# Optimization experiments

Hardware: AMD Instinct MI355X
Metric: run time of the kernel (lower is better)

Reference implementation:

```python
"""Hybrid decoder trunk: DEPTH macaron layers with parallel head-group token mixing.

Each layer:
  x = x + 0.5 * SwiGLU_1(RMSNorm(x))
  h = RMSNorm(x)
  z = h @ W_in  -> [q | k | v | conv_B | conv_C | conv_h] (one combined projection)
  attention group: sliding-window (128) GQA with per-head learned sinks and ALiBi
  conv group:      B * depthwise_causal_conv3(C * h_conv)
  x = x + concat([attn_out, conv_out]) @ W_out
  x = x + 0.5 * SwiGLU_2(RMSNorm(x))
Final RMSNorm.

Input  x: (BATCH, SEQ, D_MODEL) float32
Output y: (BATCH, SEQ, D_MODEL)
"""
import math
import jax, jax.numpy as jnp
from jax import lax

D_MODEL = 1024
BATCH = 4
SEQ = 8192
DEPTH = 2

HEAD_DIM = 64
N_Q_HEADS = 8
N_KV_HEADS = 2
GQA_GROUP = N_Q_HEADS // N_KV_HEADS
ATTN_WIDTH = N_Q_HEADS * HEAD_DIM
KV_WIDTH = N_KV_HEADS * HEAD_DIM
N_CONV_GROUPS = 8
CONV_WIDTH = N_CONV_GROUPS * HEAD_DIM
MIX_WIDTH = ATTN_WIDTH + CONV_WIDTH
CONV_K = 3
WINDOW = 128
BLOCK = 128
D_FF = 2816
NORM_EPS = 1e-6

Q_END = ATTN_WIDTH
K_END = Q_END + KV_WIDTH
V_END = K_END + KV_WIDTH
CB_END = V_END + CONV_WIDTH
CC_END = CB_END + CONV_WIDTH
CH_END = CC_END + CONV_WIDTH
IN_WIDTH = CH_END


def rms_norm(x, gain):
    xf = x.astype(jnp.float32)
    inv = lax.rsqrt(jnp.mean(xf * xf, axis=-1, keepdims=True) + NORM_EPS)
    return (xf * inv).astype(x.dtype) * gain


def swiglu(h, w_gate, w_up, w_down):
    return (jax.nn.silu(h @ w_gate) * (h @ w_up)) @ w_down


def alibi_slopes(n_heads):
    return jnp.exp2(-8.0 * jnp.arange(1, n_heads + 1, dtype=jnp.float32) / n_heads)


def short_conv(b_gate, c_gate, h_conv, conv_w):
    u = c_gate * h_conv
    w = conv_w.astype(u.dtype)[:, None, :]
    y = lax.conv_general_dilated(
        u, w, window_strides=(1,), padding=[(CONV_K - 1, 0)],
        dimension_numbers=("NWC", "WIO", "NWC"), feature_group_count=CONV_WIDTH)
    return b_gate * y


def sliding_window_attention(q, k, v, sink):
    bsz, seq = q.shape[0], q.shape[1]
    nb = seq // BLOCK
    qb = q.reshape(bsz, nb, BLOCK, N_KV_HEADS, GQA_GROUP, HEAD_DIM)
    kb = k.reshape(bsz, nb, BLOCK, N_KV_HEADS, HEAD_DIM)
    vb = v.reshape(bsz, nb, BLOCK, N_KV_HEADS, HEAD_DIM)
    pad = ((0, 0), (1, 0), (0, 0), (0, 0), (0, 0))
    k_band = jnp.concatenate([jnp.pad(kb, pad)[:, :-1], kb], axis=2)
    v_band = jnp.concatenate([jnp.pad(vb, pad)[:, :-1], vb], axis=2)

    scale = 1.0 / math.sqrt(HEAD_DIM)
    scores = jnp.einsum("bnqkgd,bnskd->bnkgqs", qb, k_band).astype(jnp.float32) * scale

    qi = jnp.arange(BLOCK)[:, None]
    kj = jnp.arange(2 * BLOCK)[None, :]
    dist = qi + BLOCK - kj
    in_window = (dist >= 0) & (dist < WINDOW)
    blk = jnp.arange(nb)[:, None, None]
    mask = in_window[None] & ((blk > 0) | (kj[None] >= BLOCK))

    slopes = alibi_slopes(N_Q_HEADS).reshape(N_KV_HEADS, GQA_GROUP)
    bias = -slopes[:, :, None, None] * dist.astype(jnp.float32)[None, None]
    scores = scores + bias[None, None]
    mask_b = mask[None, :, None, None]
    scores = jnp.where(mask_b, scores, -jnp.inf)

    sink_l = sink.astype(jnp.float32).reshape(1, 1, N_KV_HEADS, GQA_GROUP, 1, 1)
    m = jnp.maximum(jnp.max(scores, axis=-1, keepdims=True), sink_l)
    p = jnp.where(mask_b, jnp.exp(scores - m), 0.0)
    denom = jnp.sum(p, axis=-1, keepdims=True) + jnp.exp(sink_l - m)
    probs = (p / denom).astype(v.dtype)
    out = jnp.einsum("bnkgqs,bnskd->bnqkgd", probs, v_band)
    return out.reshape(bsz, seq, ATTN_WIDTH)


def setup_inputs(seed: int = 0) -> dict:
    key = jax.random.key(seed)
    ks = jax.random.split(key, 20)
    f32 = jnp.float32

    def w(k, shape, fan_in):
        return jax.random.normal(k, shape, f32) * (fan_in ** -0.5)

    def gain(k, shape):
        return 1.0 + 0.05 * jax.random.normal(k, shape, f32)

    return {
        "x": jax.random.normal(ks[0], (BATCH, SEQ, D_MODEL), f32),
        "ffn1_norm": gain(ks[1], (DEPTH, D_MODEL)),
        "ffn1_wg": w(ks[2], (DEPTH, D_MODEL, D_FF), D_MODEL),
        "ffn1_wu": w(ks[3], (DEPTH, D_MODEL, D_FF), D_MODEL),
        "ffn1_wd": w(ks[4], (DEPTH, D_FF, D_MODEL), D_FF),
        "mix_norm": gain(ks[5], (DEPTH, D_MODEL)),
        "w_in": w(ks[6], (DEPTH, D_MODEL, IN_WIDTH), D_MODEL),
        "conv_w": w(ks[7], (DEPTH, CONV_K, CONV_WIDTH), CONV_K),
        "attn_sink": 0.5 * jax.random.normal(ks[8], (DEPTH, N_Q_HEADS), f32),
        "w_out": w(ks[9], (DEPTH, MIX_WIDTH, D_MODEL), MIX_WIDTH),
        "ffn2_norm": gain(ks[10], (DEPTH, D_MODEL)),
        "ffn2_wg": w(ks[11], (DEPTH, D_MODEL, D_FF), D_MODEL),
        "ffn2_wu": w(ks[12], (DEPTH, D_MODEL, D_FF), D_MODEL),
        "ffn2_wd": w(ks[13], (DEPTH, D_FF, D_MODEL), D_FF),
        "final_norm": gain(ks[14], (D_MODEL,)),
    }


def reference(x, ffn1_norm, ffn1_wg, ffn1_wu, ffn1_wd, mix_norm, w_in, conv_w,
              attn_sink, w_out, ffn2_norm, ffn2_wg, ffn2_wu, ffn2_wd, final_norm):
    bsz, seq, _ = x.shape
    for l in range(DEPTH):
        x = x + 0.5 * swiglu(rms_norm(x, ffn1_norm[l]), ffn1_wg[l], ffn1_wu[l], ffn1_wd[l])

        h = rms_norm(x, mix_norm[l])
        z = h @ w_in[l]
        q = z[..., :Q_END].reshape(bsz, seq, N_Q_HEADS, HEAD_DIM)
        k = z[..., Q_END:K_END].reshape(bsz, seq, N_KV_HEADS, HEAD_DIM)
        v = z[..., K_END:V_END].reshape(bsz, seq, N_KV_HEADS, HEAD_DIM)
        attn_out = sliding_window_attention(q, k, v, attn_sink[l])
        conv_out = short_conv(z[..., V_END:CB_END], z[..., CB_END:CC_END],
                              z[..., CC_END:CH_END], conv_w[l])
        x = x + jnp.concatenate([attn_out, conv_out], axis=-1) @ w_out[l]

        x = x + 0.5 * swiglu(rms_norm(x, ffn2_norm[l]), ffn2_wg[l], ffn2_wu[l], ffn2_wd[l])
    return rms_norm(x, final_norm)
```

## Files before the change

kernel.hip:

```cpp
#include <hip/hip_runtime.h>
#include <hip/hip_cooperative_groups.h>
#include <cstdio>
#include <cstdint>
#include <cmath>
namespace cg = cooperative_groups;
namespace pg8 {
#define PG8_LAS __attribute__((address_space(3)))
typedef unsigned short bf16_t;
typedef short bf16x8 __attribute__((ext_vector_type(8)));
typedef float f32x4 __attribute__((ext_vector_type(4)));
typedef unsigned u32x4 __attribute__((ext_vector_type(4)));
constexpr int BM = 256, BK = 64, HALF = 128, HTB = HALF * BK * 2  , STAGE_BYTES = 8 * HTB, NXCD = 8, WGM = 8;

__host__ __device__ __forceinline__ int lds_byte(int r, int c) { const int st = (r >> 4) * 2 + (c >> 5), rr = r & 15, cc = c & 31, ob = rr * 64 + cc * 2; return st * 1024 + (ob ^ (((ob >> 9) & 1) << 5)); }
__host__ __device__ __forceinline__ void stage_rc(int b, int& R, int& C) { const int st = b / 1024, sb = b % 1024, swz = sb ^ (((sb >> 9) & 1) << 5); R = (st >> 1) * 16 + swz / 64; C = (st & 1) * 32 + (swz % 64) / 2; }
__host__ __device__ __forceinline__ int perm32(int rho) { const int n = rho >> 4, i = rho & 15; return 8 * (i >> 2) + 4 * n + (i & 3); }

struct Unit { int pm, pn; };
struct Gemm { const bf16_t* A; const bf16_t* Bt; int M, N, K; };

struct StaticOrder {
    int nM, nN, nwg, G, c;
    __host__ __device__ void init(int M, int N, int G_, int c_) { nM = M / BM; nN = N / BM; nwg = nM * nN; G = G_; c = c_; }
    __host__ __device__ bool next(int i, Unit& u) const {
        const long L = (long)i * G + c; if (L >= nwg) return false;
        int wgid = (int)L; { const int q = nwg / NXCD, r = nwg % NXCD, xcd = wgid % NXCD, off = wgid / NXCD; wgid = (xcd < r ? xcd * (q + 1) : r * (q + 1) + (xcd - r) * q) + off; }
        const int nig = WGM * nN, gid = wgid / nig, fm = gid * WGM, gsz = (nM - fm) < WGM ? (nM - fm) : WGM;
        u.pm = fm + ((wgid % nig) % gsz); u.pn = (wgid % nig) / gsz; return true;
    }
    __device__ __forceinline__ void a_ready(const Unit&) const {}
    __device__ __forceinline__ void done(const Unit&) const {}
};

__device__ __forceinline__ unsigned cvt_pk_bf16(float lo, float hi) { unsigned r; asm volatile("v_cvt_pk_bf16_f32 %0, %1, %2" : "=v"(r) : "v"(lo), "v"(hi)); return r; }
typedef float f32x2z __attribute__((ext_vector_type(2)));
__device__ __forceinline__ f32x4 zero4() { f32x2z lo, hi; asm volatile("v_pk_mov_b32 %0, 0, 0" : "=v"(lo)); asm volatile("v_pk_mov_b32 %0, 0, 0" : "=v"(hi)); return (f32x4){lo[0], lo[1], hi[0], hi[1]}; }
typedef unsigned u32x2 __attribute__((ext_vector_type(2)));
constexpr float RMS_EPS = 1e-6f, INV_D = 1.0f / 1024.0f;
__device__ __forceinline__ float silu_mul(float g, float u) { return g * __builtin_amdgcn_rcpf(1.0f + __builtin_amdgcn_exp2f(g * -1.44269504089f)) * u; }
struct NoCvt { __device__ __forceinline__ void load(int) {} __device__ __forceinline__ void mid() {} __device__ __forceinline__ void finish() {} };
template <class Cvt> struct EpiSwiglu {
    static constexpr bool PERM = true, AFTER_DRAIN = false;
    static constexpr bool NEEDS_SCALE = true;
    bf16_t* O; int ldc; const float* rowss; Cvt cvt0;
    __device__ __forceinline__ void operator()(const f32x4 (&acc)[2][2][4][2], const Unit& u, int wr, int wc, int fr, int fq, const PG8_LAS float* stab, int ui) const {
        Cvt cvt = cvt0; cvt.load(ui);
        const int row0 = u.pm * BM + wr * 64 + fr, col0 = u.pn * HALF + wc * 32 + 8 * fq;
#pragma unroll
        for (int ai = 0; ai < 2; ++ai) {
#pragma unroll
            for (int m = 0; m < 4; ++m) { const int row = row0 + ai * HALF + m * 16; const float s = stab ? stab[wr * 64 + fr + ai * HALF + m * 16] : __builtin_amdgcn_rsqf(rowss[row] * INV_D + RMS_EPS);
                const float c = s * -1.44269504089f, is2 = __builtin_amdgcn_rcpf(s * s); f32x4 o[2];
#pragma unroll
                for (int n = 0; n < 2; ++n) { const f32x4 g = acc[ai][0][m][n], uu = acc[ai][1][m][n]; const f32x4 t = g * c; f32x4 e;
                    e[0] = __builtin_amdgcn_exp2f(t[0]); e[1] = __builtin_amdgcn_exp2f(t[1]); e[2] = __builtin_amdgcn_exp2f(t[2]); e[3] = __builtin_amdgcn_exp2f(t[3]);
                    const f32x4 d = e * is2 + is2; f32x4 r; r[0] = __builtin_amdgcn_rcpf(d[0]); r[1] = __builtin_amdgcn_rcpf(d[1]); r[2] = __builtin_amdgcn_rcpf(d[2]); r[3] = __builtin_amdgcn_rcpf(d[3]);
                    o[n] = (g * uu) * r; }
                u32x4 w; w.x = cvt_pk_bf16(o[0][0], o[0][1]); w.y = cvt_pk_bf16(o[0][2], o[0][3]); w.z = cvt_pk_bf16(o[1][0], o[1][1]); w.w = cvt_pk_bf16(o[1][2], o[1][3]);
                *(u32x4*)(O + (size_t)row * ldc + col0) = w; asm volatile("" ::: "memory"); }
            if (ai == 0) cvt.mid(); }
        cvt.finish();
    }
};
struct EpiRowScale {
    static constexpr bool PERM = true, AFTER_DRAIN = false;
    static constexpr bool NEEDS_SCALE = true;
    bf16_t* O; int ldc; const float* rowss;
    __device__ __forceinline__ void operator()(const f32x4 (&acc)[2][2][4][2], const Unit& u, int wr, int wc, int fr, int fq, const PG8_LAS float* stab, int ui) const {
        const int row0 = u.pm * BM + wr * 64 + fr, col0 = u.pn * BM + wc * 32 + 8 * fq;
#pragma unroll
        for (int ai = 0; ai < 2; ++ai)
#pragma unroll
            for (int m = 0; m < 4; ++m) { const int row = row0 + ai * HALF + m * 16; const float s = stab ? stab[wr * 64 + fr + ai * HALF + m * 16] : __builtin_amdgcn_rsqf(rowss[row] * INV_D + RMS_EPS);
#pragma unroll
                for (int bj = 0; bj < 2; ++bj) { const f32x4 v0 = acc[ai][bj][m][0] * s, v1 = acc[ai][bj][m][1] * s;
                    u32x4 w; w.x = cvt_pk_bf16(v0[0], v0[1]); w.y = cvt_pk_bf16(v0[2], v0[3]); w.z = cvt_pk_bf16(v1[0], v1[1]); w.w = cvt_pk_bf16(v1[2], v1[3]);
                    *(u32x4*)(O + (size_t)row * ldc + col0 + bj * HALF) = w; } asm volatile("" ::: "memory"); }
    }
};
struct EpiResid {
    static constexpr bool PERM = true, AFTER_DRAIN = false;
    static constexpr bool NEEDS_SCALE = false;
    bf16_t* xb; float* rowss_out; float alpha;
    __device__ __forceinline__ void operator()(const f32x4 (&acc)[2][2][4][2], const Unit& u, int wr, int wc, int fr, int fq, const PG8_LAS float*, int) const {
        const int row0 = u.pm * BM + wr * 64 + fr, col0 = u.pn * BM + wc * 32 + 8 * fq;
        bf16_t* p0 = xb + (size_t)row0 * 1024 + col0;
        u32x4 pre[2][4][2];
#pragma unroll
        for (int ai = 0; ai < 2; ++ai)
#pragma unroll
            for (int m = 0; m < 4; ++m)
#pragma unroll
                for (int bj = 0; bj < 2; ++bj) pre[ai][m][bj] = *(const u32x4*)(p0 + (size_t)(ai * HALF + m * 16) * 1024 + bj * HALF);
        asm volatile("" ::: "memory");
#pragma unroll
        for (int ai = 0; ai < 2; ++ai)
#pragma unroll
            for (int m = 0; m < 4; ++m) { f32x4 ssv = {0.f, 0.f, 0.f, 0.f};
#pragma unroll
                for (int bj = 0; bj < 2; ++bj) { const u32x4 b = pre[ai][m][bj];
                    f32x4 b0, b1; b0[0] = __uint_as_float(b.x << 16); b0[1] = __uint_as_float(b.x & 0xffff0000u); b0[2] = __uint_as_float(b.y << 16); b0[3] = __uint_as_float(b.y & 0xffff0000u);
                    b1[0] = __uint_as_float(b.z << 16); b1[1] = __uint_as_float(b.z & 0xffff0000u); b1[2] = __uint_as_float(b.w << 16); b1[3] = __uint_as_float(b.w & 0xffff0000u);
                    const f32x4 o0 = acc[ai][bj][m][0] * alpha + b0, o1 = acc[ai][bj][m][1] * alpha + b1;
                    ssv = o0 * o0 + ssv; ssv = o1 * o1 + ssv;
                    u32x4 w; w.x = cvt_pk_bf16(o0[0], o0[1]); w.y = cvt_pk_bf16(o0[2], o0[3]); w.z = cvt_pk_bf16(o1[0], o1[1]); w.w = cvt_pk_bf16(o1[2], o1[3]);
                    *(u32x4*)(p0 + (size_t)(ai * HALF + m * 16) * 1024 + bj * HALF) = w; }
                float ss = (ssv[0] + ssv[1]) + (ssv[2] + ssv[3]);
                ss += __shfl_xor(ss, 16); ss += __shfl_xor(ss, 32);
                if (fq == 0) unsafeAtomicAdd(rowss_out + row0 + ai * HALF + m * 16, ss); }
    }
};
template <class Epi, class Sched, bool ALIGN_EPI = false, bool SP2 = false>
__device__ __forceinline__ void gemm_phase(PG8_LAS unsigned char* lds, const Gemm g, const Sched& S, const Epi& E) {
    int tid_ = threadIdx.x; asm volatile("" : "+v"(tid_));
    const int tid = tid_, wid = __builtin_amdgcn_readfirstlane(tid >> 6), lane = tid & 63, wr = wid >> 2, wc = wid & 3, fr = lane & 15, fq = lane >> 4;
    const int K = g.K, nt = K / BK;
    PG8_LAS float* const stab = (PG8_LAS float*)(lds + STAGE_BYTES + 1024);
    unsigned voffA[2], voffB[2];
#pragma unroll
    for (int i = 0; i < 2; ++i) { int R, C; stage_rc(tid * 16 + i * 8192, R, C); const int Rb = Epi::PERM ? ((R & ~31) + perm32(R & 31)) : R;
        voffA[i] = (unsigned)(R * K + C) * 2u; voffB[i] = (unsigned)(Rb * K + C) * 2u; }
    const size_t kstep = (size_t)(BK * 2);
    const size_t hstep = (size_t)HALF * K * 2;
    const size_t tstep = 2 * hstep;
    const unsigned ldsw = (unsigned)wid * 1024u;
    const int aoff = lds_byte(wr * 64 + fr, fq * 8), boff = lds_byte(wc * 32 + fr, fq * 8);
#define PG8_SA(b, h) (((b) * 2 + (h)) * HTB)
#define PG8_SB(b, h) ((4 + (b) * 2 + (h)) * HTB)
#define PG8_STAGE(bufoff, gbase, voff) do { _Pragma("unroll") for (int _i = 0; _i < 2; ++_i) \
        __builtin_amdgcn_global_load_lds((const unsigned*)((const char*)(gbase) + (voff)[_i]), (PG8_LAS unsigned*)(lds + (bufoff) + ldsw + _i * 8192), 16, 0, 0); } while (0)
#define PG8_LDA(dst, b, h) do { _Pragma("unroll") for (int m = 0; m < 4; ++m) _Pragma("unroll") for (int k = 0; k < 2; ++k) dst[m][k] = *(const PG8_LAS bf16x8*)(lds + PG8_SA(b, h) + aoff + m * 2048 + k * 1024); } while (0)
#define PG8_LDB(dst, b, h) do { _Pragma("unroll") for (int n = 0; n < 2; ++n) _Pragma("unroll") for (int k = 0; k < 2; ++k) dst[n][k] = *(const PG8_LAS bf16x8*)(lds + PG8_SB(b, h) + boff + n * 2048 + k * 1024); } while (0)
#define PG8_MMA(ai, bj, At, Bt) do { __builtin_amdgcn_s_setprio(1); _Pragma("unroll") for (int m = 0; m < 4; ++m) _Pragma("unroll") for (int n = 0; n < 2; ++n) _Pragma("unroll") for (int k = 0; k < 2; ++k) \
        acc[ai][bj][m][n] = __builtin_amdgcn_mfma_f32_16x16x32_bf16(Bt[n][k], At[m][k], acc[ai][bj][m][n], 0, 0, 0); __builtin_amdgcn_s_setprio(0); } while (0)
#define PG8_WAIT_V(n) asm volatile("s_waitcnt vmcnt(" #n ")" ::: "memory")
#define PG8_WAIT_L(n) asm volatile("s_waitcnt lgkmcnt(" #n ")" ::: "memory")
#define PG8_BAR __builtin_amdgcn_s_barrier()
#define PG8_SCHED __builtin_amdgcn_sched_barrier(0)
    Unit cur, nxt; int ui = 0;
    if (!S.next(0, cur)) return;
    f32x4 acc[2][2][4][2];
#pragma unroll
    for (int a = 0; a < 2; ++a)
#pragma unroll
        for (int b = 0; b < 2; ++b)
#pragma unroll
            for (int m = 0; m < 4; ++m)
#pragma unroll
                for (int n = 0; n < 2; ++n) acc[a][b][m][n] = zero4();
    bf16x8 At[4][2], B0[2][2], B1[2][2];
    const char* cA = (const char*)g.A + (size_t)cur.pm * tstep; const char* cB = (const char*)g.Bt + (size_t)cur.pn * tstep;
    S.a_ready(cur);
    if constexpr (SP2) {
        PG8_STAGE(PG8_SB(0, 0), cB, voffB); PG8_STAGE(PG8_SB(0, 1), cB + hstep, voffB); PG8_STAGE(PG8_SA(0, 0), cA, voffA); PG8_STAGE(PG8_SA(0, 1), cA + hstep, voffA);
        if constexpr (Epi::NEEDS_SCALE) { Unit tu;
        for (int i = 0; i < 12 && S.next(i, tu); ++i) if (tid < 256) stab[i * 256 + tid] = __builtin_amdgcn_rsqf(E.rowss[tu.pm * BM + tid] * INV_D + RMS_EPS);
// ... 38 lines not shown
            PG8_LDA(At, 0, 1); PG8_STAGE(PG8_SA(0, 0), a2, voffA);
            PG8_BAR; PG8_WAIT_L(0); PG8_MMA(1, 0, At, B0); PG8_BAR; PG8_SCHED;
            PG8_STAGE(PG8_SB(0, 1), b2 + hstep, voffB);
            PG8_WAIT_V(6); PG8_BAR; PG8_MMA(1, 1, At, B1); PG8_BAR;
            PG8_LDB(B0, 1, 0); PG8_SCHED; PG8_LDA(At, 1, 0); PG8_STAGE(PG8_SA(0, 1), a2 + hstep, voffA);
            PG8_WAIT_L(8); PG8_BAR; PG8_WAIT_L(0); PG8_MMA(0, 0, At, B0); PG8_BAR; PG8_SCHED;
            PG8_LDB(B1, 1, 1); PG8_STAGE(PG8_SB(1, 0), b3, voffB);
            PG8_BAR; PG8_WAIT_L(0); PG8_MMA(0, 1, At, B1); PG8_BAR;
            PG8_LDA(At, 1, 1); PG8_STAGE(PG8_SA(1, 0), a3, voffA);
            PG8_BAR; PG8_WAIT_L(0); PG8_MMA(1, 0, At, B0); PG8_BAR; PG8_SCHED;
            PG8_STAGE(PG8_SB(1, 1), b3 + hstep, voffB);
            PG8_WAIT_V(6); PG8_BAR; PG8_MMA(1, 1, At, B1); PG8_BAR;
            }
        }
        if constexpr (ALIGN_EPI) { if (wr == 0) PG8_BAR; }
        if constexpr (!Epi::AFTER_DRAIN) { E(acc, cur, wr, wc, fr, fq, ui < 12 ? stab + ui * 256 : (const PG8_LAS float*)nullptr, ui); S.done(cur); }
        if (!has_next) break;
#pragma unroll
        for (int a = 0; a < 2; ++a)
#pragma unroll
            for (int b = 0; b < 2; ++b)
#pragma unroll
                for (int m = 0; m < 4; ++m)
#pragma unroll
                    for (int n = 0; n < 2; ++n) acc[a][b][m][n] = zero4();
        cur = nxt; cA = nA; cB = nB; ++ui;
        if constexpr (ALIGN_EPI) { if (wr == 1) PG8_BAR; }
    }
    PG8_WAIT_V(0);
    if constexpr (!ALIGN_EPI) { if (wr == 0) PG8_BAR; }
    PG8_BAR;
    if constexpr (Epi::AFTER_DRAIN) { E.fused(acc, cur, wr, wc, fr, fq, lds, wid, lane); S.done(cur); }
#undef PG8_SA
#undef PG8_SB
#undef PG8_STAGE
#undef PG8_LDA
#undef PG8_LDB
#undef PG8_MMA
#undef PG8_WAIT_V
#undef PG8_WAIT_L
#undef PG8_BAR
#undef PG8_SCHED
}
}

constexpr int NB = 4, SEQ = 8192, DM = 1024, FF = 2816, T = NB * SEQ, INW = 2304, HD = 64;
constexpr size_t MiB = 1u << 20;
constexpr size_t SZ_GU = (size_t)2 * FF * DM * 2, SZ_D = (size_t)DM * FF * 2, SZ_IN = (size_t)INW * DM * 2, SZ_OUT = (size_t)DM * DM * 2;
constexpr size_t OFF_GU1 = 0, OFF_D1 = OFF_GU1 + SZ_GU, OFF_IN = OFF_D1 + SZ_D, OFF_OUT = OFF_IN + SZ_IN, OFF_GU2 = OFF_OUT + SZ_OUT, OFF_D2 = OFF_GU2 + SZ_GU, SZ_LAYER = OFF_D2 + SZ_D;
constexpr size_t WS_ROWSS = 0;
constexpr size_t WS_W = 1 * MiB;
constexpr size_t WS_XB = 81 * MiB;
constexpr size_t WS_ACT = 145 * MiB;
constexpr size_t WS_Z = WS_ACT;
constexpr int ZP = FF;
constexpr size_t WS_MIX = 321 * MiB;
constexpr size_t WS_BAR = 385 * MiB;
constexpr size_t WS_END = 386 * MiB;
static_assert(WS_W + 2 * SZ_LAYER <= WS_XB && WS_XB + (size_t)T * DM * 2 <= WS_ACT && WS_ACT + (size_t)T * FF * 2 <= WS_MIX && WS_MIX + (size_t)T * DM * 2 <= WS_BAR, "ws map");
constexpr int LDS_BYTES = 147456;

#define GAS __attribute__((address_space(1)))
#define LAS __attribute__((address_space(3)))
typedef unsigned short bf16;
typedef unsigned v4u __attribute__((ext_vector_type(4)));
typedef unsigned v2u __attribute__((ext_vector_type(2)));
typedef float f32x4 __attribute__((ext_vector_type(4)));
typedef float f32x8 __attribute__((ext_vector_type(8)));
typedef float f32x16 __attribute__((ext_vector_type(16)));
typedef short bf16x8 __attribute__((ext_vector_type(8)));
typedef short s16x4 __attribute__((ext_vector_type(4)));
#define LDS_WAIT() asm volatile("s_waitcnt lgkmcnt(0)" ::: "memory")
using pg8::cvt_pk_bf16;

__device__ __forceinline__ float wave_sum(float v) {
#pragma unroll
    for (int o = 1; o < 64; o <<= 1) v += __shfl_xor(v, o);
    return v;
}
struct Args { const float* in[15]; float* out; unsigned char* ws; };
constexpr int I_G = (DM / 64) * (FF / 64), I_D = (FF / 64) * (DM / 64), I_IN = (DM / 64) * (INW / 64), I_OUT = (DM / 64) * (DM / 64);
constexpr int I_LAYER = 4 * I_G + 2 * I_D + I_IN + I_OUT;
constexpr int I_FIRST = 2 * I_G;
constexpr int I_REST = I_LAYER - I_FIRST;
struct CvtItem {
    f32x4 v[2][8]; const float* gain; bf16* dst; int K, k8; bool on;
    template <bool ISSUE = true> __device__ __forceinline__ void load_item(const Args& a, int l, int r, int lane) {
        unsigned char* wl = a.ws + WS_W + (size_t)l * SZ_LAYER; const size_t lg = (size_t)l * DM * FF;
        const float* W; int N, mode; const float* g = nullptr; bf16* WT; K = DM;
        if (r < I_G) { W = a.in[2] + lg; N = FF; g = a.in[1] + l * DM; WT = (bf16*)(wl + OFF_GU1); mode = 1; }
        else if ((r -= I_G) < I_G) { W = a.in[3] + lg; N = FF; g = a.in[1] + l * DM; WT = (bf16*)(wl + OFF_GU1); mode = 2; }
        else if ((r -= I_G) < I_D) { W = a.in[4] + lg; N = DM; K = FF; WT = (bf16*)(wl + OFF_D1); mode = 0; }
        else if ((r -= I_D) < I_IN) { W = a.in[6] + (size_t)l * DM * INW; N = INW; g = a.in[5] + l * DM; WT = (bf16*)(wl + OFF_IN); mode = 0; }
        else if ((r -= I_IN) < I_OUT) { W = a.in[9] + (size_t)l * DM * DM; N = DM; WT = (bf16*)(wl + OFF_OUT); mode = 0; }
        else if ((r -= I_OUT) < I_G) { W = a.in[11] + lg; N = FF; g = a.in[10] + l * DM; WT = (bf16*)(wl + OFF_GU2); mode = 1; }
        else if ((r -= I_G) < I_G) { W = a.in[12] + lg; N = FF; g = a.in[10] + l * DM; WT = (bf16*)(wl + OFF_GU2); mode = 2; }
        else { r -= I_G; W = a.in[13] + lg; N = DM; K = FF; WT = (bf16*)(wl + OFF_D2); mode = 0; }
        const int nblk = N / 64, kb = r / nblk, nb = r % nblk, k0 = 64 * kb, n0 = 64 * nb, j = lane >> 3, q = lane & 7;
        const float* src = W + (size_t)(k0 + 8 * j) * N + n0 + 4 * q; src_ = src; N_ = N;
        if constexpr (ISSUE) {
#pragma unroll
        for (int hh = 0; hh < 2; ++hh)
#pragma unroll
            for (int i = 0; i < 8; ++i) v[hh][i] = __builtin_nontemporal_load((const f32x4*)(src + (size_t)i * N + 32 * hh)); }
        const int r0 = (mode == 0) ? n0 : (256 * (n0 / 128) + (n0 % 128) + (mode == 2 ? 128 : 0));
        dst = WT + (size_t)(r0 + 4 * q) * K + k0 + 8 * j; k8 = k0 + 8 * j; gain = g;
    }
    const float* src_; int N_;
    __device__ __forceinline__ void load_half(int hh) {
#pragma unroll
        for (int i = 0; i < 8; ++i) v[0][i] = __builtin_nontemporal_load((const f32x4*)(src_ + (size_t)i * N_ + 32 * hh));
    }
    __device__ __forceinline__ void finish_half(int hh) {
        if (gain) { const f32x4 g0 = *(const f32x4*)(gain + k8), g1 = *(const f32x4*)(gain + k8 + 4);
            v[0][0] *= g0[0]; v[0][1] *= g0[1]; v[0][2] *= g0[2]; v[0][3] *= g0[3]; v[0][4] *= g1[0]; v[0][5] *= g1[1]; v[0][6] *= g1[2]; v[0][7] *= g1[3]; }
#pragma unroll
        for (int nn = 0; nn < 4; ++nn) { v4u o; o.x = cvt_pk_bf16(v[0][0][nn], v[0][1][nn]); o.y = cvt_pk_bf16(v[0][2][nn], v[0][3][nn]); o.z = cvt_pk_bf16(v[0][4][nn], v[0][5][nn]); o.w = cvt_pk_bf16(v[0][6][nn], v[0][7][nn]);
            *(v4u*)(dst + (size_t)(32 * hh + nn) * K) = o; }
    }
    __device__ __forceinline__ void finish_item() {
        if (gain) { const f32x4 g0 = *(const f32x4*)(gain + k8), g1 = *(const f32x4*)(gain + k8 + 4);
#pragma unroll
            for (int hh = 0; hh < 2; ++hh) { v[hh][0] *= g0[0]; v[hh][1] *= g0[1]; v[hh][2] *= g0[2]; v[hh][3] *= g0[3]; v[hh][4] *= g1[0]; v[hh][5] *= g1[1]; v[hh][6] *= g1[2]; v[hh][7] *= g1[3]; } }
#pragma unroll
        for (int hh = 0; hh < 2; ++hh)
#pragma unroll
            for (int nn = 0; nn < 4; ++nn) { v4u o; o.x = cvt_pk_bf16(v[hh][0][nn], v[hh][1][nn]); o.y = cvt_pk_bf16(v[hh][2][nn], v[hh][3][nn]); o.z = cvt_pk_bf16(v[hh][4][nn], v[hh][5][nn]); o.w = cvt_pk_bf16(v[hh][6][nn], v[hh][7][nn]);
                *(v4u*)(dst + (size_t)(32 * hh + nn) * K) = o; }
    }
};
struct CvtRest {
    const Args* a; CvtItem it;
    __device__ __forceinline__ void load(int ui) {
        const int lane = threadIdx.x & 63, gw = blockIdx.x * 8 + __builtin_amdgcn_readfirstlane(threadIdx.x >> 6), NGW = gridDim.x * 8;
        const int j = ui * NGW + (NGW - 1 - gw); it.on = j < I_REST;
        if (it.on) { const int jj = j + I_FIRST; it.load_item<false>(*a, jj / I_LAYER, jj % I_LAYER, lane); it.load_half(0); }
    }
    __device__ __forceinline__ void mid() { if (it.on) { it.finish_half(0); it.load_half(1); } }
    __device__ __forceinline__ void finish() { if (it.on) it.finish_half(1); }
};

__device__ __forceinline__ void p0_prologue(const Args& a) {
    int tid_ = threadIdx.x; asm volatile("" : "+v"(tid_));
    const int tid = tid_, lane = tid & 63, wave = tid >> 6;
    const int gw = blockIdx.x * 8 + wave, NGW = gridDim.x * 8;
    for (int it = NGW - 1 - gw; it < I_FIRST; it += NGW) { CvtItem c; c.load_item(a, 0, it, lane); c.finish_item(); }
    float* rowss = (float*)(a.ws + WS_ROWSS); bf16* XB = (bf16*)(a.ws + WS_XB);
    for (int m = gw * 4; m < T; m += NGW * 4) { const f32x4* xr = (const f32x4*)(a.in[0] + (size_t)m * DM) + lane; f32x4 v[4][4];
#pragma unroll
        for (int rr = 0; rr < 4; ++rr)
#pragma unroll
            for (int j = 0; j < 4; ++j) v[rr][j] = __builtin_nontemporal_load(xr + rr * 256 + 64 * j);
#pragma unroll
        for (int rr = 0; rr < 4; ++rr) { float s = 0.f;
#pragma unroll
            for (int j = 0; j < 4; ++j) s += (v[rr][j].x * v[rr][j].x + v[rr][j].y * v[rr][j].y) + (v[rr][j].z * v[rr][j].z + v[rr][j].w * v[rr][j].w);
            s = wave_sum(s); if (lane == 0) rowss[m + rr] = s;
            v2u* o8 = (v2u*)(XB + (size_t)(m + rr) * DM) + lane;
#pragma unroll
            for (int j = 0; j < 4; ++j) { v2u w; w.x = cvt_pk_bf16(v[rr][j].x, v[rr][j].y); w.y = cvt_pk_bf16(v[rr][j].z, v[rr][j].w); o8[64 * j] = w; } } }
    for (int i = blockIdx.x * 512 + tid; i < 7 * T; i += gridDim.x * 512) rowss[T + i] = 0.f;
}

__device__ __forceinline__ void cvt_layer1(const Args& a) {
    int tid_ = threadIdx.x; asm volatile("" : "+v"(tid_));
    const int lane = tid_ & 63, wave = tid_ >> 6; int w, nw;
    if (gridDim.x == 256) { if (blockIdx.x < 128) return; w = (blockIdx.x - 128) * 8 + wave; nw = 1024; } else { w = blockIdx.x * 8 + wave; nw = gridDim.x * 8; }
    for (int it = w; it < I_LAYER; it += nw) { CvtItem c; c.load_item(a, 1, it, lane); c.finish_item(); }
}

__device__ __forceinline__ void final_norm(const Args& a) {
    int tid_ = threadIdx.x; asm volatile("" : "+v"(tid_));
    const int tid = tid_, lane = tid & 63, wave = tid >> 6; const int gw = blockIdx.x * 8 + wave, NGW = gridDim.x * 8;
    const float* rowss = (const float*)(a.ws + WS_ROWSS) + 6 * T; const bf16* XB = (const bf16*)(a.ws + WS_XB);
    f32x4 g[4];
#pragma unroll
    for (int j = 0; j < 4; ++j) g[j] = ((const f32x4*)a.in[14])[lane + 64 * j];
    const bool quad = (gridDim.x == 256); const int qx = blockIdx.x & 7, qp = (blockIdx.x >> 3) & 7, qk = blockIdx.x >> 6;
    const int m_lo = quad ? 256 * (16 * qx + qp + 8 * (qk >> 1)) + 128 * (qk & 1) + 16 * wave : gw * 4, m_hi = quad ? m_lo + 16 : T, m_st = quad ? 4 : NGW * 4;
    for (int m = m_lo; m < m_hi; m += m_st) { v2u v[4][4]; float s[4];
#pragma unroll
        for (int rr = 0; rr < 4; ++rr) { s[rr] = __builtin_amdgcn_rsqf(rowss[m + rr] * pg8::INV_D + pg8::RMS_EPS);
#pragma unroll
            for (int j = 0; j < 4; ++j) v[rr][j] = ((const v2u*)(XB + (size_t)(m + rr) * DM))[lane + 64 * j]; }
#pragma unroll
        for (int rr = 0; rr < 4; ++rr) { f32x4* o = (f32x4*)(a.out + (size_t)(m + rr) * DM) + lane;
#pragma unroll
            for (int j = 0; j < 4; ++j) { f32x4 x; x[0] = __uint_as_float(v[rr][j].x << 16); x[1] = __uint_as_float(v[rr][j].x & 0xffff0000u); x[2] = __uint_as_float(v[rr][j].y << 16); x[3] = __uint_as_float(v[rr][j].y & 0xffff0000u);
                __builtin_nontemporal_store(x * s[rr] * g[j], o + 64 * j); } } }
}

constexpr int KP = 72, VP = 260;
constexpr int ATT_K_OFF = 0, ATT_V_OFF = 256 * KP * 2;
__device__ __forceinline__ int crow(int r, int hi) { return (r & 3) + 8 * (r >> 2) + 4 * hi; }
__device__ __forceinline__ f32x8 bf8_to_f32(v4u v) { f32x8 o; o[0] = __uint_as_float(v.x << 16); o[1] = __uint_as_float(v.x & 0xffff0000u); o[2] = __uint_as_float(v.y << 16); o[3] = __uint_as_float(v.y & 0xffff0000u);
    o[4] = __uint_as_float(v.z << 16); o[5] = __uint_as_float(v.z & 0xffff0000u); o[6] = __uint_as_float(v.w << 16); o[7] = __uint_as_float(v.w & 0xffff0000u); return o; }

__device__ __forceinline__ void attn_conv_phase(LAS unsigned char* lds, const bf16* Z, bf16* MIX, const float* sink, const float* convw, bool quad) {
    int tid_ = threadIdx.x; asm volatile("" : "+v"(tid_));
    const int tid = tid_, lane = tid & 63, wid = tid >> 6, lq = lane & 31, hi = lane >> 5;
    constexpr float LOG2E = 1.44269504089f;
    const int u_first = quad ? 4 * (16 * (blockIdx.x & 7) + ((blockIdx.x >> 3) & 7) + 8 * (blockIdx.x >> 7)) + 2 * ((blockIdx.x >> 6) & 1) : blockIdx.x, u_step = quad ? 1 : gridDim.x, u_end = quad ? u_first + 2 : 512;
    for (int u = u_first; u < u_end; u += u_step) {
        const int kvh = u & 1, n = (u >> 1) & 63, b = u >> 7;
        const size_t rowb = (size_t)b * SEQ;
        v4u kreg[4], v0reg[2], v1reg[2];
#pragma unroll
        for (int jj = 0; jj < 4; ++jj) { const int c = tid + 512 * jj, key = c >> 3, part = c & 7;
            int t = n * 128 - 128 + key; if (t < 0) t = key;
            kreg[jj] = *(const v4u*)(Z + (rowb + t) * ZP + 512 + kvh * 64 + part * 8); }
#pragma unroll
        for (int jj = 0; jj < 2; ++jj) { const int c = tid + 512 * jj, kp = c >> 3, part = c & 7;
            int t = n * 128 - 128 + 2 * kp; if (t < 0) t = 2 * kp;
            const bf16* src = Z + (rowb + t) * ZP + 640 + kvh * 64 + part * 8;
            v0reg[jj] = *(const v4u*)src; v1reg[jj] = *(const v4u*)(src + ZP); }
        { const int c0 = (tid & 63) * 8, r0 = u * 64 + (tid >> 6) * 8, t0 = r0 & (SEQ - 1);
          const f32x8 w0 = *(const f32x8*)(convw + c0), w1 = *(const f32x8*)(convw + 512 + c0), w2 = *(const f32x8*)(convw + 1024 + c0);
          const int rlo = (t0 > 0) ? r0 - 2 : r0;
          v4u hc[2], hh[2];
#pragma unroll
          for (int i = 0; i < 2; ++i) { const bf16* zr = Z + (size_t)(rlo + i) * ZP; hc[i] = *(const v4u*)(zr + 1280 + c0); hh[i] = *(const v4u*)(zr + 1792 + c0); }
          f32x8 u2, u1;
#pragma unroll
          for (int hb = 0; hb < 2; ++hb) {
              v4u zc[4], zh[4], zb[4];
#pragma unroll
              for (int i = 0; i < 4; ++i) { const bf16* zr = Z + (size_t)(r0 + 4 * hb + i) * ZP; zb[i] = *(const v4u*)(zr + 768 + c0); zc[i] = *(const v4u*)(zr + 1280 + c0); zh[i] = *(const v4u*)(zr + 1792 + c0); }
              if (hb == 0) { u2 = bf8_to_f32(hc[0]) * bf8_to_f32(hh[0]); u1 = bf8_to_f32(hc[1]) * bf8_to_f32(hh[1]);
                  if (t0 == 0) {
#pragma unroll
                      for (int i = 0; i < 8; ++i) { u1[i] = 0.f; u2[i] = 0.f; } } }
#pragma unroll
              for (int i = 0; i < 4; ++i) { const f32x8 u0 = bf8_to_f32(zc[i]) * bf8_to_f32(zh[i]);
                  const f32x8 y = bf8_to_f32(zb[i]) * (w0 * u2 + w1 * u1 + w2 * u0);
                  v4u o; o.x = cvt_pk_bf16(y[0], y[1]); o.y = cvt_pk_bf16(y[2], y[3]); o.z = cvt_pk_bf16(y[4], y[5]); o.w = cvt_pk_bf16(y[6], y[7]);
                  *(v4u*)(MIX + (size_t)(r0 + 4 * hb + i) * DM + 512 + c0) = o; u2 = u1; u1 = u0; }
              asm volatile("" ::: "memory"); } }
#pragma unroll
        for (int jj = 0; jj < 4; ++jj) { const int c = tid + 512 * jj, key = c >> 3, part = c & 7;
            *(LAS v4u*)(lds + ATT_K_OFF + key * (KP * 2) + part * 16) = kreg[jj]; }
#pragma unroll
        for (int jj = 0; jj < 2; ++jj) { const int c = tid + 512 * jj, kp = c >> 3, part = c & 7; const v4u v0 = v0reg[jj], v1 = v1reg[jj];
            LAS unsigned* d = (LAS unsigned*)(lds + ATT_V_OFF) + (8 * part) * (VP / 2) + kp;
            d[0 * (VP / 2)] = (v0.x & 0xffffu) | (v1.x << 16); d[1 * (VP / 2)] = (v0.x >> 16) | (v1.x & 0xffff0000u);
            d[2 * (VP / 2)] = (v0.y & 0xffffu) | (v1.y << 16); d[3 * (VP / 2)] = (v0.y >> 16) | (v1.y & 0xffff0000u);
            d[4 * (VP / 2)] = (v0.z & 0xffffu) | (v1.z << 16); d[5 * (VP / 2)] = (v0.z >> 16) | (v1.z & 0xffff0000u);
            d[6 * (VP / 2)] = (v0.w & 0xffffu) | (v1.w << 16); d[7 * (VP / 2)] = (v0.w >> 16) | (v1.w & 0xffff0000u); }
        __syncthreads();
        for (int it = wid; it < 16; it += 8) {
            const int g = it >> 2, qc = it & 3, h = kvh * 4 + g, q0 = qc * 32;
            const size_t qrow = rowb + (size_t)n * 128 + q0 + lq;
// ... 60 lines not shown
#pragma unroll
                for (int r4 = 0; r4 < 4; ++r4) { v2u w; w.x = cvt_pk_bf16(ot[dt][4 * r4 + 0] * inv, ot[dt][4 * r4 + 1] * inv); w.y = cvt_pk_bf16(ot[dt][4 * r4 + 2] * inv, ot[dt][4 * r4 + 3] * inv);
                    *(v2u*)(orow + dt * 32 + 8 * r4 + 4 * hi) = w; }
        }
        __syncthreads();
    }
}

#define RLX_AGENT __ATOMIC_RELAXED, __HIP_MEMORY_SCOPE_AGENT
#define XB_TMO      128
#define XB_XCNT(j)  (256  + 64 * (j))
#define XB_XSUB(j)  (1280 + 64 * (j))
#define XB_XGEN(j)  (2304 + 64 * (j))
#define XB_TOP      3328
#define XB_TOPGEN   3392
#define XCD_BAR_WORDS 3456
#define XB_SPIN_CAP (1u << 18)

__device__ __forceinline__ unsigned xb_ld(unsigned* p)              { return __hip_atomic_load(p, __ATOMIC_RELAXED, __HIP_MEMORY_SCOPE_AGENT); }
__device__ __forceinline__ unsigned xb_add(unsigned* p, unsigned v) { return __hip_atomic_fetch_add(p, v, __ATOMIC_RELAXED, __HIP_MEMORY_SCOPE_AGENT); }
__device__ __forceinline__ unsigned xb_xcc_id() { return (unsigned)__builtin_amdgcn_s_getreg((3 << 11) | 20) & 0xFu; }
#define XB_SPIN(cond, bar) do { unsigned _sp = 0; while (cond) { __builtin_amdgcn_s_sleep(1); \
    if ((++_sp & 255u) == 0u) { if (xb_ld(&(bar)[XB_TMO])) break; if (_sp > XB_SPIN_CAP) { atomicAdd(&(bar)[XB_TMO], 1u); break; } } } } while (0)

struct XcdBarrier {
    unsigned* bar; unsigned x;
    unsigned total;
    volatile LAS unsigned* st;
};

__device__ __forceinline__ XcdBarrier xcd_barrier_post(unsigned* bar, volatile LAS unsigned* st, unsigned total) {
    XcdBarrier b; b.bar = bar; b.x = xb_xcc_id(); b.st = st; b.total = total;
    if (threadIdx.x == 0) (void)xb_add(&bar[XB_XCNT(b.x)], 1u);
    return b;
}
__device__ __forceinline__ void xcd_barrier_complete(unsigned* bar, unsigned x, unsigned G, unsigned& nloc, unsigned& nx) {
    unsigned sum, cnt, mine, sp = 0u;
    for (;;) {
        sum = 0u; cnt = 0u; mine = 0u;
#pragma unroll
        for (unsigned j = 0; j < 16; ++j) { const unsigned c = xb_ld(&bar[XB_XCNT(j)]); sum += c; cnt += (c > 0u) ? 1u : 0u; mine = (j == x) ? c : mine; }
        if (sum == G) break;
        __builtin_amdgcn_s_sleep(1);
        if ((++sp & 255u) == 0u) { if (xb_ld(&bar[XB_TMO])) break; if (sp > XB_SPIN_CAP) { atomicAdd(&bar[XB_TMO], 1u); break; } }
    }
    nloc = mine > 0u ? mine : 1u; nx = cnt > 0u ? cnt : 1u;
}

__device__ __forceinline__ void xcd_barrier(const XcdBarrier& b) {
    asm volatile("s_waitcnt vmcnt(0)" ::: "memory");
    __syncthreads();
    if (threadIdx.x == 0) {
        unsigned* bar = b.bar;
        __builtin_amdgcn_s_waitcnt(0);
        unsigned nloc = b.st[0], nx = b.st[1];
        if (nloc == 0u) { xcd_barrier_complete(bar, b.x, b.total, nloc, nx); b.st[0] = nloc; b.st[1] = nx; }
        const unsigned old = xb_add(&bar[XB_XSUB(b.x)], 1u);
        const unsigned gen = old / nloc;
        if (old + 1u == (gen + 1u) * nloc) {
            __builtin_amdgcn_fence(__ATOMIC_RELEASE, "agent");
            asm volatile("s_waitcnt vmcnt(0)" ::: "memory");
            const unsigned og = xb_add(&bar[XB_TOP], 1u);
            const unsigned tg = og / nx;
            if (og + 1u == (tg + 1u) * nx) xb_add(&bar[XB_TOPGEN], 1u);
            else XB_SPIN(xb_ld(&bar[XB_TOPGEN]) == tg, bar);
            __builtin_amdgcn_fence(__ATOMIC_ACQUIRE, "agent");
            xb_add(&bar[XB_XGEN(b.x)], 1u);
            asm volatile("s_waitcnt vmcnt(0)" ::: "memory");
        } else {
            XB_SPIN(xb_ld(&bar[XB_XGEN(b.x)]) == gen, bar);
            __builtin_amdgcn_fence(__ATOMIC_ACQUIRE, "agent");
            asm volatile("s_waitcnt vmcnt(0)" ::: "memory");
        }
    }
    __syncthreads();
}

__device__ __forceinline__ void quad_barrier(unsigned* qbase, int q, int mode, unsigned ntarget) {
    asm volatile("s_waitcnt vmcnt(0)" ::: "memory");
    __syncthreads();
    if (threadIdx.x == 0) {
        unsigned* qw = qbase + 64 * q;
        const unsigned mask = xb_ld(qw + 1);
        bool rel = (mask & (mask - 1u)) != 0u || (mode & 4);
        if (mode & 1) { const int x = q & 7, p = q >> 3;
            rel = rel || xb_ld(qbase + 64 * (p < 7 ? q + 8 : q - 56) + 1) != mask; if (p == 7 && x < 7) rel = rel || xb_ld(qbase + 64 * (q - 55) + 1) != mask; }
        if (rel) { __builtin_amdgcn_fence(__ATOMIC_RELEASE, "agent"); asm volatile("s_waitcnt vmcnt(0)" ::: "memory"); }
        if (mode & 4) xb_add(qbase + 64 * 64, 1u);
        const unsigned old = xb_add(qw, 1u), target = (old / 4u + 1u) * 4u; unsigned sp = 0u;
        while (xb_ld(qw) < target) { __builtin_amdgcn_s_sleep(1); if (++sp > XB_SPIN_CAP) break; }
        if (mode & 8) { sp = 0u; while (xb_ld(qbase + 64 * 64) < gridDim.x) { __builtin_amdgcn_s_sleep(1); if (++sp > XB_SPIN_CAP) break; } }
        if (mode & 3) { const int x = q & 7, p = q >> 3; int n0, n1 = -1;
            if (mode & 1) { if (p > 0) n0 = q - 8; else { n0 = q + 56; if (x > 0) n1 = q + 55; } }
            else           { if (p < 7) n0 = q + 8; else { n0 = q - 56; if (x < 7) n1 = q - 55; } }
            sp = 0u; while (xb_ld(qbase + 64 * n0) < ntarget) { __builtin_amdgcn_s_sleep(1); if (++sp > XB_SPIN_CAP) break; }
            if (n1 >= 0) { sp = 0u; while (xb_ld(qbase + 64 * n1) < ntarget) { __builtin_amdgcn_s_sleep(1); if (++sp > XB_SPIN_CAP) break; } } }
        __builtin_amdgcn_fence(__ATOMIC_ACQUIRE, "agent"); asm volatile("s_waitcnt vmcnt(0)" ::: "memory");
    }
    __syncthreads();
}
#define MKBAR(b) XcdBarrier b; { unsigned char* w_ = a.ws; asm volatile("" : "+s"(w_)); b.bar = (unsigned*)(w_ + WS_BAR); b.x = xb_xcc_id(); b.st = (volatile LAS unsigned*)(lds + 131072); b.total = gridDim.x; }
#define GSYNC() do { MKBAR(b_); xcd_barrier(b_); } while (0)
#define QSYNC(mode, ntarget) do { if (gridDim.x == 256) { unsigned char* w_ = a.ws; asm volatile("" : "+s"(w_)); quad_barrier((unsigned*)(w_ + WS_BAR) + XCD_BAR_WORDS, (int)(blockIdx.x & 63u), (mode), (ntarget)); } \
    else { MKBAR(b_); xcd_barrier(b_); } } while (0)
#define LSYNC() QSYNC(0, 0u)
__global__ void __launch_bounds__(512, 2) mk_fwd(Args a) {
    extern __shared__ __attribute__((aligned(16))) unsigned char lds_raw[];
    LAS unsigned char* lds = (LAS unsigned char*)lds_raw;
    cg::grid_group grid = cg::this_grid();
    float* rowss = (float*)(a.ws + WS_ROWSS);
    bf16* XB = (bf16*)(a.ws + WS_XB); bf16* ACT = (bf16*)(a.ws + WS_ACT); bf16* Zb = (bf16*)(a.ws + WS_Z); bf16* MIX = (bf16*)(a.ws + WS_MIX);
    const int G = gridDim.x, cb = blockIdx.x;

    if (threadIdx.x < 4) ((LAS unsigned*)(lds + 131072))[threadIdx.x] = 0u;
    __syncthreads();
    (void)xcd_barrier_post((unsigned*)(a.ws + WS_BAR), (volatile LAS unsigned*)(lds + 131072), gridDim.x);
    if (threadIdx.x == 0) __hip_atomic_fetch_or((unsigned*)(a.ws + WS_BAR) + XCD_BAR_WORDS + 64 * (blockIdx.x & 63u) + 1, 1u << xb_xcc_id(), __ATOMIC_RELAXED, __HIP_MEMORY_SCOPE_AGENT);
    if (a.ws == nullptr) grid.sync();
    p0_prologue(a);
    GSYNC();
#pragma unroll 1
    for (int l = 0; l < 2; ++l) {
        unsigned char* wl = a.ws + WS_W + (size_t)l * SZ_LAYER;
        const int qs0 = (l == 0) ? 0 : 7;
        {
            pg8::Gemm g{XB, (const bf16*)(wl + OFF_GU1), T, 2 * FF, DM}; pg8::StaticOrder S; S.init(T, 2 * FF, G, cb);
            if (l == 0) { CvtRest cv; cv.a = &a; cv.it.on = false; pg8::EpiSwiglu<CvtRest> E{ACT, FF, rowss + (3 * l + 0) * T, cv};
                pg8::gemm_phase<pg8::EpiSwiglu<CvtRest>, pg8::StaticOrder, true, true>(lds, g, S, E); }
            else { pg8::EpiSwiglu<pg8::NoCvt> E{ACT, FF, rowss + (3 * l + 0) * T, pg8::NoCvt{}};
                pg8::gemm_phase<pg8::EpiSwiglu<pg8::NoCvt>, pg8::StaticOrder, true, true>(lds, g, S, E); } }
        if (l == 0) GSYNC(); else LSYNC();
        {
            pg8::Gemm g{ACT, (const bf16*)(wl + OFF_D1), T, DM, FF}; pg8::StaticOrder S; S.init(T, DM, G, cb);
            pg8::EpiResid E{XB, rowss + (3 * l + 1) * T, 0.5f};
            pg8::gemm_phase<pg8::EpiResid, pg8::StaticOrder, true, true>(lds, g, S, E); }
        LSYNC();
        {
            pg8::Gemm g{XB, (const bf16*)(wl + OFF_IN), T, INW, DM}; pg8::StaticOrder S; S.init(T, INW, G, cb);
            pg8::EpiRowScale E{Zb, ZP, rowss + (3 * l + 1) * T};
            pg8::gemm_phase<pg8::EpiRowScale, pg8::StaticOrder, true, true>(lds, g, S, E); }
        if (l == 0) cvt_layer1(a);
        QSYNC(l == 0 ? 5 : 1, 4u * (unsigned)(qs0 + 2));
        attn_conv_phase(lds, Zb, MIX, a.in[8] + l * 8, a.in[7] + l * 3 * 512, gridDim.x == 256);
        LSYNC();
        {
            pg8::Gemm g{MIX, (const bf16*)(wl + OFF_OUT), T, DM, DM}; pg8::StaticOrder S; S.init(T, DM, G, cb);
            pg8::EpiResid E{XB, rowss + (3 * l + 2) * T, 1.0f};
            pg8::gemm_phase<pg8::EpiResid, pg8::StaticOrder, true, true>(lds, g, S, E); }
        QSYNC(2, 4u * (unsigned)(qs0 + 3));
        {
            pg8::Gemm g{XB, (const bf16*)(wl + OFF_GU2), T, 2 * FF, DM}; pg8::StaticOrder S; S.init(T, 2 * FF, G, cb);
            pg8::EpiSwiglu<pg8::NoCvt> E{ACT, FF, rowss + (3 * l + 2) * T, pg8::NoCvt{}};
            pg8::gemm_phase<pg8::EpiSwiglu<pg8::NoCvt>, pg8::StaticOrder, true, true>(lds, g, S, E); }
        LSYNC();
        {
            pg8::Gemm g{ACT, (const bf16*)(wl + OFF_D2), T, DM, FF}; pg8::StaticOrder S; S.init(T, DM, G, cb);
            pg8::EpiResid E{XB, rowss + (3 * l + 3) * T, 0.5f};
            pg8::gemm_phase<pg8::EpiResid, pg8::StaticOrder, true, true>(lds, g, S, E); }
        QSYNC(l == 0 ? 8 : 0, 0u);
    }
    final_norm(a);
}

extern "C" void kernel_launch(void* const* d_in, const int* in_sizes, int n_in, void* d_out, int out_size, void* d_ws, size_t ws_size, hipStream_t stream) {
    static int grid_blocks = 0;
    if (!grid_blocks) {
        if (n_in != 15 || out_size != T * DM || ws_size < WS_END) { fprintf(stderr, "kernel_launch: unexpected shapes (n_in %d out %d ws %zu)\n", n_in, out_size, ws_size); grid_blocks = -1; return; }
        int dev = 0, cus = 0, per_cu = 0;
        (void)hipGetDevice(&dev);
        (void)hipDeviceGetAttribute(&cus, hipDeviceAttributeMultiprocessorCount, dev);
        (void)hipFuncSetAttribute((const void*)mk_fwd, hipFuncAttributeMaxDynamicSharedMemorySize, LDS_BYTES);
        (void)hipOccupancyMaxActiveBlocksPerMultiprocessor(&per_cu, (const void*)mk_fwd, 512, LDS_BYTES);
        if (per_cu < 1) per_cu = 1;
        grid_blocks = cus * per_cu;
    }
    if (grid_blocks < 0) return;
    if (hipMemsetAsync((unsigned char*)d_ws + WS_BAR, 0, (XCD_BAR_WORDS + 64 * 64 + 64) * 4, stream) != hipSuccess) { fprintf(stderr, "kernel_launch: memset of the barrier words failed\n"); return; }
    Args a{};
    for (int i = 0; i < 15; ++i) a.in[i] = (const float*)d_in[i];
    a.out = (float*)d_out; a.ws = (unsigned char*)d_ws;
    void* args[] = {&a};
    hipError_t e = hipLaunchCooperativeKernel((void*)mk_fwd, dim3(grid_blocks), dim3(512), args, LDS_BYTES, stream);
    if (e != hipSuccess) fprintf(stderr, "cooperative launch failed: %s (grid %d)\n", hipGetErrorString(e), grid_blocks);
}
```

Baseline: 2.400 ms.

## Move layer-1 weight conversion into the early overlap loop and simplify barriers

Removes the separate cvt_layer1 step that ran between the layer-0 input projection and attention. The layer-1 weight-conversion items now go into the CvtRest stream (I_REST covers both layers), which overlaps with the GEMM epilogues. The special barrier modes (4 and 8) and their extra grid-wide counter are dropped, so the end-of-layer sync becomes a plain LSYNC. Separately, the per-row norm scales in the SwiGLU and row-scale epilogues are now computed up front, so the loads are hoisted ahead of the math. This puts more conversion work into the first FFN epilogues and relaxes sync, with some risk of ordering bugs if layer-1 weights are not ready in time.

```diff
diff --git a/kernel.hip b/kernel.hip
--- a/kernel.hip
+++ b/kernel.hip
@@ -46,10 +46,15 @@
     __device__ __forceinline__ void operator()(const f32x4 (&acc)[2][2][4][2], const Unit& u, int wr, int wc, int fr, int fq, const PG8_LAS float* stab, int ui) const {
         Cvt cvt = cvt0; cvt.load(ui);
         const int row0 = u.pm * BM + wr * 64 + fr, col0 = u.pn * HALF + wc * 32 + 8 * fq;
+        float sv[2][4];
+#pragma unroll
+        for (int ai = 0; ai < 2; ++ai)
+#pragma unroll
+            for (int m = 0; m < 4; ++m) sv[ai][m] = stab ? stab[wr * 64 + fr + ai * HALF + m * 16] : __builtin_amdgcn_rsqf(rowss[u.pm * BM + wr * 64 + fr + ai * HALF + m * 16] * INV_D + RMS_EPS);
 #pragma unroll
         for (int ai = 0; ai < 2; ++ai) {
 #pragma unroll
-            for (int m = 0; m < 4; ++m) { const int row = row0 + ai * HALF + m * 16; const float s = stab ? stab[wr * 64 + fr + ai * HALF + m * 16] : __builtin_amdgcn_rsqf(rowss[row] * INV_D + RMS_EPS);
+            for (int m = 0; m < 4; ++m) { const int row = row0 + ai * HALF + m * 16; const float s = sv[ai][m];
                 const float c = s * -1.44269504089f, is2 = __builtin_amdgcn_rcpf(s * s); f32x4 o[2];
 #pragma unroll
                 for (int n = 0; n < 2; ++n) { const f32x4 g = acc[ai][0][m][n], uu = acc[ai][1][m][n]; const f32x4 t = g * c; f32x4 e;
@@ -68,10 +73,15 @@
     bf16_t* O; int ldc; const float* rowss;
     __device__ __forceinline__ void operator()(const f32x4 (&acc)[2][2][4][2], const Unit& u, int wr, int wc, int fr, int fq, const PG8_LAS float* stab, int ui) const {
         const int row0 = u.pm * BM + wr * 64 + fr, col0 = u.pn * BM + wc * 32 + 8 * fq;
+        float sv[2][4];
 #pragma unroll
         for (int ai = 0; ai < 2; ++ai)
 #pragma unroll
-            for (int m = 0; m < 4; ++m) { const int row = row0 + ai * HALF + m * 16; const float s = stab ? stab[wr * 64 + fr + ai * HALF + m * 16] : __builtin_amdgcn_rsqf(rowss[row] * INV_D + RMS_EPS);
+            for (int m = 0; m < 4; ++m) sv[ai][m] = stab ? stab[wr * 64 + fr + ai * HALF + m * 16] : __builtin_amdgcn_rsqf(rowss[u.pm * BM + wr * 64 + fr + ai * HALF + m * 16] * INV_D + RMS_EPS);
+#pragma unroll
+        for (int ai = 0; ai < 2; ++ai)
+#pragma unroll
+            for (int m = 0; m < 4; ++m) { const int row = row0 + ai * HALF + m * 16; const float s = sv[ai][m];
 #pragma unroll
                 for (int bj = 0; bj < 2; ++bj) { const f32x4 v0 = acc[ai][bj][m][0] * s, v1 = acc[ai][bj][m][1] * s;
                     u32x4 w; w.x = cvt_pk_bf16(v0[0], v0[1]); w.y = cvt_pk_bf16(v0[2], v0[3]); w.z = cvt_pk_bf16(v1[0], v1[1]); w.w = cvt_pk_bf16(v1[2], v1[3]);
@@ -276,7 +286,7 @@
 constexpr int I_G = (DM / 64) * (FF / 64), I_D = (FF / 64) * (DM / 64), I_IN = (DM / 64) * (INW / 64), I_OUT = (DM / 64) * (DM / 64);
 constexpr int I_LAYER = 4 * I_G + 2 * I_D + I_IN + I_OUT;
 constexpr int I_FIRST = 2 * I_G;
-constexpr int I_REST = I_LAYER - I_FIRST;
+constexpr int I_REST = 2 * I_LAYER - I_FIRST;
 struct CvtItem {
     f32x4 v[2][8]; const float* gain; bf16* dst; int K, k8; bool on;
     template <bool ISSUE = true> __device__ __forceinline__ void load_item(const Args& a, int l, int r, int lane) {
@@ -354,13 +364,6 @@
 #pragma unroll
             for (int j = 0; j < 4; ++j) { v2u w; w.x = cvt_pk_bf16(v[rr][j].x, v[rr][j].y); w.y = cvt_pk_bf16(v[rr][j].z, v[rr][j].w); o8[64 * j] = w; } } }
     for (int i = blockIdx.x * 512 + tid; i < 7 * T; i += gridDim.x * 512) rowss[T + i] = 0.f;
-}
-
-__device__ __forceinline__ void cvt_layer1(const Args& a) {
-    int tid_ = threadIdx.x; asm volatile("" : "+v"(tid_));
-    const int lane = tid_ & 63, wave = tid_ >> 6; int w, nw;
-    if (gridDim.x == 256) { if (blockIdx.x < 128) return; w = (blockIdx.x - 128) * 8 + wave; nw = 1024; } else { w = blockIdx.x * 8 + wave; nw = gridDim.x * 8; }
-    for (int it = w; it < I_LAYER; it += nw) { CvtItem c; c.load_item(a, 1, it, lane); c.finish_item(); }
 }
 
 __device__ __forceinline__ void final_norm(const Args& a) {
@@ -587,16 +590,14 @@
     if (threadIdx.x == 0) {
         unsigned* qw = qbase + 64 * q;
         const unsigned mask = xb_ld(qw + 1);
-        bool rel = (mask & (mask - 1u)) != 0u || (mode & 4);
-        if (mode & 1) { const int x = q & 7, p = q >> 3;
+        bool rel = (mask & (mask - 1u)) != 0u;
+        if (mode == 1) { const int x = q & 7, p = q >> 3;
             rel = rel || xb_ld(qbase + 64 * (p < 7 ? q + 8 : q - 56) + 1) != mask; if (p == 7 && x < 7) rel = rel || xb_ld(qbase + 64 * (q - 55) + 1) != mask; }
         if (rel) { __builtin_amdgcn_fence(__ATOMIC_RELEASE, "agent"); asm volatile("s_waitcnt vmcnt(0)" ::: "memory"); }
-        if (mode & 4) xb_add(qbase + 64 * 64, 1u);
         const unsigned old = xb_add(qw, 1u), target = (old / 4u + 1u) * 4u; unsigned sp = 0u;
         while (xb_ld(qw) < target) { __builtin_amdgcn_s_sleep(1); if (++sp > XB_SPIN_CAP) break; }
-        if (mode & 8) { sp = 0u; while (xb_ld(qbase + 64 * 64) < gridDim.x) { __builtin_amdgcn_s_sleep(1); if (++sp > XB_SPIN_CAP) break; } }
-        if (mode & 3) { const int x = q & 7, p = q >> 3; int n0, n1 = -1;
-            if (mode & 1) { if (p > 0) n0 = q - 8; else { n0 = q + 56; if (x > 0) n1 = q + 55; } }
+        if (mode != 0) { const int x = q & 7, p = q >> 3; int n0, n1 = -1;
+            if (mode == 1) { if (p > 0) n0 = q - 8; else { n0 = q + 56; if (x > 0) n1 = q + 55; } }
             else           { if (p < 7) n0 = q + 8; else { n0 = q - 56; if (x < 7) n1 = q - 55; } }
             sp = 0u; while (xb_ld(qbase + 64 * n0) < ntarget) { __builtin_amdgcn_s_sleep(1); if (++sp > XB_SPIN_CAP) break; }
             if (n1 >= 0) { sp = 0u; while (xb_ld(qbase + 64 * n1) < ntarget) { __builtin_amdgcn_s_sleep(1); if (++sp > XB_SPIN_CAP) break; } } }
@@ -644,8 +645,7 @@
             pg8::Gemm g{XB, (const bf16*)(wl + OFF_IN), T, INW, DM}; pg8::StaticOrder S; S.init(T, INW, G, cb);
             pg8::EpiRowScale E{Zb, ZP, rowss + (3 * l + 1) * T};
             pg8::gemm_phase<pg8::EpiRowScale, pg8::StaticOrder, true, true>(lds, g, S, E); }
-        if (l == 0) cvt_layer1(a);
-        QSYNC(l == 0 ? 5 : 1, 4u * (unsigned)(qs0 + 2));
+        QSYNC(1, 4u * (unsigned)(qs0 + 2));
         attn_conv_phase(lds, Zb, MIX, a.in[8] + l * 8, a.in[7] + l * 3 * 512, gridDim.x == 256);
         LSYNC();
         {
@@ -662,7 +662,7 @@
             pg8::Gemm g{ACT, (const bf16*)(wl + OFF_D2), T, DM, FF}; pg8::StaticOrder S; S.init(T, DM, G, cb);
             pg8::EpiResid E{XB, rowss + (3 * l + 3) * T, 0.5f};
             pg8::gemm_phase<pg8::EpiResid, pg8::StaticOrder, true, true>(lds, g, S, E); }
-        QSYNC(l == 0 ? 8 : 0, 0u);
+        LSYNC();
     }
     final_norm(a);
 }
@@ -680,7 +680,7 @@
         grid_blocks = cus * per_cu;
     }
     if (grid_blocks < 0) return;
-    if (hipMemsetAsync((unsigned char*)d_ws + WS_BAR, 0, (XCD_BAR_WORDS + 64 * 64 + 64) * 4, stream) != hipSuccess) { fprintf(stderr, "kernel_launch: memset of the barrier words failed\n"); return; }
+    if (hipMemsetAsync((unsigned char*)d_ws + WS_BAR, 0, (XCD_BAR_WORDS + 64 * 64) * 4, stream) != hipSuccess) { fprintf(stderr, "kernel_launch: memset of the barrier words failed\n"); return; }
     Args a{};
     for (int i = 0; i < 15; ++i) a.in[i] = (const float*)d_in[i];
     a.out = (float*)d_out; a.ws = (unsigned char*)d_ws;
```

Result: no change. 2.360 ms (-1.6%).
